# Performance work log

Hardware: AMD Instinct MI355X
Metric: run time of the kernel (lower is better)

The kernel has to match this reference:

```python
"""One layer of a hybrid diffusion / flow-matching backbone over latent tokens with an un-noised context prefix.

Inputs:
  x      (BATCH, SEQ, D_MODEL)      noisy latent tokens, flattened grid (row = t // GRID_W, col = t % GRID_W)
  c      (BATCH, D_MODEL)           per-sample conditioning vector (timestep + pooled condition)
  ctx    (BATCH, CTX_LEN, D_MODEL)  context tokens (no grid, no position)
  c_ctx  (D_MODEL,)                 learned constant modulation vector for context tokens
  + per-layer weights stacked on a leading DEPTH axis.
Output: latent stream (BATCH, SEQ, D_MODEL).

Layer: macaron half-step SwiGLU FFN -> parallel head groups [2-D neighbourhood attention | gated short conv]
       from one combined input projection, concatenated into one output projection -> macaron half-step SwiGLU FFN.
Every sub-layer: pre-RMSNorm + adaLN shift/scale/gate (latent: from c, context: from c_ctx, same linear map).
"""
import jax, jax.numpy as jnp
from jax import lax
import numpy as np

D_MODEL = 2048
BATCH = 1
SEQ = 16384
DEPTH = 1

GRID_W = 64
CTX_LEN = 256
N_HEADS_ATTN = 16
HEAD_DIM = 64
D_ATTN = N_HEADS_ATTN * HEAD_DIM
D_MIX = D_MODEL
D_CONV = D_MIX - D_ATTN
CONV_WIDTH = 3
WIN_H = 8
WIN_W = 16
ROW_BLOCK = 2
D_FF = 5632
ROPE_BASE = 10000.0
EPS = 1e-6
N_MOD = 9
SPLITS = (D_ATTN, 2 * D_ATTN, 3 * D_ATTN, 3 * D_ATTN + D_CONV, 3 * D_ATTN + 2 * D_CONV)
D_IN = 3 * D_ATTN + 3 * D_CONV


def rmsnorm(x, g):
    xf = x.astype(jnp.float32)
    y = xf * lax.rsqrt(jnp.mean(xf * xf, axis=-1, keepdims=True) + EPS)
    return (y * g.astype(jnp.float32)).astype(x.dtype)


def modulate(h, shift, scale):
    return h * (1 + scale) + shift


def ada_mod(cvec, w_ada, b_ada):
    m = jax.nn.silu(cvec) @ w_ada + b_ada
    return jnp.split(m[..., None, :], N_MOD, axis=-1)


def half_ffn(x, mods, g_norm, w_in, w_out):
    shift, scale, gate = mods
    h = modulate(rmsnorm(x, g_norm), shift, scale)
    a, b = jnp.split(h @ w_in, 2, axis=-1)
    return x + 0.5 * gate * ((jax.nn.silu(a) * b) @ w_out)


def heads(t):
    return t.reshape(t.shape[0], t.shape[1], -1, HEAD_DIM)


def _rotate(xa, pos):
    nf = xa.shape[-1] // 2
    inv = ROPE_BASE ** (-jnp.arange(nf, dtype=jnp.float32) / nf)
    ang = pos.astype(jnp.float32)[:, None] * inv[None, :]
    cos = jnp.cos(ang)[None, :, None, :].astype(xa.dtype)
    sin = jnp.sin(ang)[None, :, None, :].astype(xa.dtype)
    x1, x2 = xa[..., :nf], xa[..., nf:]
    return jnp.concatenate([x1 * cos - x2 * sin, x1 * sin + x2 * cos], axis=-1)


def axial_rope(t, pos_r, pos_c):
    half = t.shape[-1] // 2
    return jnp.concatenate([_rotate(t[..., :half], pos_r), _rotate(t[..., half:], pos_c)], axis=-1)


def neighbourhood_attention(q, k, v, k_ctx, v_ctx, rpb, rows):
    B, S, H, Dh = q.shape
    kh = min(WIN_H, rows)
    n_blocks = rows // ROW_BLOCK
    scale = Dh ** -0.5
    qg = q.reshape(B, rows, GRID_W, H, Dh)
    kg = k.reshape(B, rows, GRID_W, H, Dh)
    vg = v.reshape(B, rows, GRID_W, H, Dh)
    cols = np.arange(GRID_W)
    col_start = np.clip(cols - WIN_W // 2, 0, GRID_W - WIN_W)
    col_idx = col_start[:, None] + np.arange(WIN_W)[None, :]
    dc = col_idx - cols[:, None] + (WIN_W - 1)

    def block(bi):
        r = bi * ROW_BLOCK + jnp.arange(ROW_BLOCK)
        rs = jnp.clip(r - kh // 2, 0, rows - kh)
        row_idx = rs[:, None] + jnp.arange(kh)[None, :]
        dr = row_idx - r[:, None] + (WIN_H - 1)
        qb = lax.dynamic_slice_in_dim(qg, bi * ROW_BLOCK, ROW_BLOCK, axis=1)
        kb = kg[:, row_idx][:, :, :, col_idx]
        vb = vg[:, row_idx][:, :, :, col_idx]
        bias = rpb[:, dr[:, None, :, None], dc[None, :, None, :]]
        bias = jnp.transpose(bias, (1, 2, 0, 3, 4))
        s_loc = jnp.einsum('brwhd,brkwjhd->brwhkj', qb, kb) * scale + bias
        s_ctx = jnp.einsum('brwhd,blhd->brwhl', qb, k_ctx) * scale
        s = jnp.concatenate([s_loc.reshape(B, ROW_BLOCK, GRID_W, H, kh * WIN_W), s_ctx], axis=-1)
        p = jax.nn.softmax(s.astype(jnp.float32), axis=-1).astype(v.dtype)
        p_loc = p[..., :kh * WIN_W].reshape(B, ROW_BLOCK, GRID_W, H, kh, WIN_W)
        p_ctx = p[..., kh * WIN_W:]
        return (jnp.einsum('brwhkj,brkwjhd->brwhd', p_loc, vb)
                + jnp.einsum('brwhl,blhd->brwhd', p_ctx, v_ctx))

    out = lax.map(block, jnp.arange(n_blocks))
    return jnp.moveaxis(out, 0, 1).reshape(B, S, H * Dh)


def context_attention(q, k, v):
    B, L, H, Dh = q.shape
    s = jnp.einsum('blhd,bmhd->bhlm', q, k) * (Dh ** -0.5)
    p = jax.nn.softmax(s.astype(jnp.float32), axis=-1).astype(v.dtype)
    return jnp.einsum('bhlm,bmhd->blhd', p, v).reshape(B, L, H * Dh)


def gated_short_conv(bg, cg, u, conv_w, conv_b):
    z = cg * u
    S = z.shape[1]
    pad = CONV_WIDTH // 2
    zp = jnp.pad(z, ((0, 0), (pad, pad), (0, 0)))
    y = conv_b
    for j in range(CONV_WIDTH):
        y = y + zp[:, j:j + S] * conv_w[j]
    return bg * y


def setup_inputs(seed: int = 0) -> dict:
    key = jax.random.key(seed)
    ks = jax.random.split(key, 24)
    f32 = jnp.float32
    L, D = DEPTH, D_MODEL

    def nrm(k, shape, s):
        return jax.random.normal(k, shape, f32) * s

    def gain(k, shape):
        return 1.0 + 0.05 * jax.random.normal(k, shape, f32)

    return {
        "x": nrm(ks[0], (BATCH, SEQ, D), 1.0),
        "c": nrm(ks[1], (BATCH, D), 1.0),
        "ctx": nrm(ks[2], (BATCH, CTX_LEN, D), 1.0),
        "c_ctx": nrm(ks[3], (D,), 1.0),
        "w_ada": nrm(ks[4], (L, D, N_MOD * D), 0.5 * D ** -0.5),
        "b_ada": nrm(ks[5], (L, N_MOD * D), 0.02),
        "ff1_norm": gain(ks[6], (L, D)),
        "ff1_w_in": nrm(ks[7], (L, D, 2 * D_FF), D ** -0.5),
        "ff1_w_out": nrm(ks[8], (L, D_FF, D), D_FF ** -0.5),
        "mix_norm": gain(ks[9], (L, D)),
        "w_in": nrm(ks[10], (L, D, D_IN), D ** -0.5),
        "q_norm": gain(ks[11], (L, HEAD_DIM)),
        "k_norm": gain(ks[12], (L, HEAD_DIM)),
        "rpb": nrm(ks[13], (L, N_HEADS_ATTN, 2 * WIN_H - 1, 2 * WIN_W - 1), 0.1),
        "conv_w": nrm(ks[14], (L, CONV_WIDTH, D_CONV), CONV_WIDTH ** -0.5),
        "conv_b": nrm(ks[15], (L, D_CONV), 0.02),
        "out_norm_attn": gain(ks[16], (L, D_ATTN)),
        "out_norm_conv": gain(ks[17], (L, D_CONV)),
        "w_out": nrm(ks[18], (L, D_MIX, D), D_MIX ** -0.5),
        "ff2_norm": gain(ks[19], (L, D)),
        "ff2_w_in": nrm(ks[20], (L, D, 2 * D_FF), D ** -0.5),
        "ff2_w_out": nrm(ks[21], (L, D_FF, D), D_FF ** -0.5),
    }


def reference(x, c, ctx, c_ctx, w_ada, b_ada, ff1_norm, ff1_w_in, ff1_w_out, mix_norm, w_in,
              q_norm, k_norm, rpb, conv_w, conv_b, out_norm_attn, out_norm_conv, w_out,
              ff2_norm, ff2_w_in, ff2_w_out):
    B, S, _ = x.shape
    rows = S // GRID_W
    pos = jnp.arange(S, dtype=jnp.int32)
    pos_r, pos_c = pos // GRID_W, pos % GRID_W

    for l in range(DEPTH):
        update_ctx = l < DEPTH - 1
        mx = ada_mod(c, w_ada[l], b_ada[l])
        mc = ada_mod(c_ctx[None], w_ada[l], b_ada[l])

        x = half_ffn(x, mx[0:3], ff1_norm[l], ff1_w_in[l], ff1_w_out[l])
        ctx = half_ffn(ctx, mc[0:3], ff1_norm[l], ff1_w_in[l], ff1_w_out[l])

        hx = modulate(rmsnorm(x, mix_norm[l]), mx[3], mx[4])
        hc = modulate(rmsnorm(ctx, mix_norm[l]), mc[3], mc[4])
        q, k, v, bg, cg, u = jnp.split(hx @ w_in[l], SPLITS, axis=-1)
        q = axial_rope(rmsnorm(heads(q), q_norm[l]), pos_r, pos_c)
        k = axial_rope(rmsnorm(heads(k), k_norm[l]), pos_r, pos_c)
        v = heads(v)
        if update_ctx:
            qc, kc, vc, bgc, cgc, uc = jnp.split(hc @ w_in[l], SPLITS, axis=-1)
        else:
            kc, vc = jnp.split(hc @ w_in[l][:, D_ATTN:3 * D_ATTN], 2, axis=-1)
        kc = rmsnorm(heads(kc), k_norm[l])
        vc = heads(vc)

        attn = neighbourhood_attention(q, k, v, kc, vc, rpb[l], rows)
        conv = gated_short_conv(bg, cg, u, conv_w[l], conv_b[l])
        y = jnp.concatenate([rmsnorm(attn, out_norm_attn[l]), rmsnorm(conv, out_norm_conv[l])],
                            axis=-1) @ w_out[l]
        if update_ctx:
            attn_c = context_attention(rmsnorm(heads(qc), q_norm[l]), kc, vc)
            conv_c = gated_short_conv(bgc, cgc, uc, conv_w[l], conv_b[l])
            yc = jnp.concatenate([rmsnorm(attn_c, out_norm_attn[l]), rmsnorm(conv_c, out_norm_conv[l])],
                                 axis=-1) @ w_out[l]
            ctx = ctx + mc[5] * yc
        x = x + mx[5] * y

        x = half_ffn(x, mx[6:9], ff2_norm[l], ff2_w_in[l], ff2_w_out[l])
        if update_ctx:
            ctx = half_ffn(ctx, mc[6:9], ff2_norm[l], ff2_w_in[l], ff2_w_out[l])
    return x
```

## Files before the change

kernel.hip:

```cpp
#include <hip/hip_runtime.h>
#include <cstdio>
#include <cstdint>

#define LAS __attribute__((address_space(3)))
typedef unsigned short bf16_t;
typedef short bf16x8 __attribute__((ext_vector_type(8)));
typedef float f32x4 __attribute__((ext_vector_type(4)));
typedef float f32x16 __attribute__((ext_vector_type(16)));
typedef unsigned u32x4 __attribute__((ext_vector_type(4)));
typedef unsigned u32x2 __attribute__((ext_vector_type(2)));

#ifndef MK_N_LAUNCHES
#define MK_N_LAUNCHES 1
#endif

constexpr int SEQ = 16384, CTX = 256, MT = SEQ + CTX, DM = 2048, FF = 5632, FF2 = 2 * FF, DIN = 6144, DA = 1024, NH = 16;
constexpr int NMOD = 9 * DM;
constexpr float EPS = 1e-6f, LOG2E = 1.4426950408889634f;
constexpr int KSPLIT = 32;

constexpr size_t MiB = 1u << 20;
constexpr size_t WS_MODS = 0;
constexpr size_t WS_ROPE = 256 * 1024;
constexpr size_t WS_MPART = 1 * MiB;
constexpr size_t WS_SSQ = 6 * MiB;
constexpr size_t WS_WT1 = 8 * MiB, WS_WT2 = 52 * MiB, WS_WT3 = 74 * MiB, WS_WT4 = 98 * MiB, WS_WT5 = 106 * MiB, WS_WT6 = 150 * MiB;
constexpr size_t WS_H = 172 * MiB;
constexpr size_t WS_X1 = 237 * MiB;
constexpr size_t WS_G = 367 * MiB;
constexpr size_t WS_Q = 367 * MiB, WS_K = 399 * MiB, WS_VT = 432 * MiB, WS_BG = 465 * MiB, WS_Z = 497 * MiB;
constexpr size_t WS_END = 546 * MiB;

__device__ __forceinline__ unsigned cvt_pk_bf16(float lo, float hi) { unsigned r; asm("v_cvt_pk_bf16_f32 %0, %1, %2" : "=v"(r) : "v"(lo), "v"(hi)); return r; }
__device__ __forceinline__ float bf2f(unsigned short b) { return __builtin_bit_cast(float, (unsigned)b << 16); }
__device__ __forceinline__ float wave_sum(float v) {
#pragma unroll
    for (int o = 1; o < 64; o <<= 1) v += __shfl_xor(v, o);
    return v;
}
__device__ __forceinline__ float silu_f(float a) { return a * __builtin_amdgcn_rcpf(1.0f + __builtin_amdgcn_exp2f(-a * LOG2E)); }

namespace pg8 {
constexpr int BM = 256, BK = 64, HALF = 128, HTB = HALF * BK * 2, STAGE_BYTES = 8 * HTB, NXCD = 8, WGM = 8;
__host__ __device__ __forceinline__ int lds_byte(int r, int c) { const int st = (r >> 4) * 2 + (c >> 5), rr = r & 15, cc = c & 31, ob = rr * 64 + cc * 2; return st * 1024 + (ob ^ (((ob >> 9) & 1) << 5)); }
__host__ __device__ __forceinline__ void stage_rc(int b, int& R, int& C) { const int st = b / 1024, sb = b % 1024, swz = sb ^ (((sb >> 9) & 1) << 5); R = (st >> 1) * 16 + swz / 64; C = (st & 1) * 32 + (swz % 64) / 2; }
__host__ __device__ __forceinline__ int perm32(int rho) { const int n = rho >> 4, i = rho & 15; return 8 * (i >> 2) + 4 * n + (i & 3); }

struct Unit { int pm, pn, kind; const char* pa; const char* pb; };

template <class Epi, class Sched>
__device__ __forceinline__ void gemm_phase(LAS unsigned char* lds, const int K, const Sched& S, const Epi& E) {
    const int tid = threadIdx.x, wid = __builtin_amdgcn_readfirstlane(tid >> 6), lane = tid & 63, wr = wid >> 2, wc = wid & 3, fr = lane & 15, fq = lane >> 4;
    const int nt = K / BK;
    unsigned voffA[2], voffB[2];
#pragma unroll
    for (int i = 0; i < 2; ++i) { int R, C; stage_rc(tid * 16 + i * 8192, R, C); const int Rb = (R & ~31) + perm32(R & 31);
        voffA[i] = (unsigned)(R * K + C) * 2u; voffB[i] = (unsigned)(Rb * K + C) * 2u; }
    const size_t kstep = (size_t)(BK * 2);
    const size_t hstep = (size_t)HALF * K * 2;
    const unsigned ldsw = (unsigned)wid * 1024u;
    const int aoff = lds_byte(wr * 64 + fr, fq * 8), boff = lds_byte(wc * 32 + fr, fq * 8);
#define PG8_SA(b, h) (((b) * 2 + (h)) * HTB)
#define PG8_SB(b, h) ((4 + (b) * 2 + (h)) * HTB)
#define PG8_STAGE(bufoff, gbase, voff) do { _Pragma("unroll") for (int _i = 0; _i < 2; ++_i) \
        __builtin_amdgcn_global_load_lds((const unsigned*)((const char*)(gbase) + (voff)[_i]), (LAS unsigned*)(lds + (bufoff) + ldsw + _i * 8192), 16, 0, 0); } while (0)
#define PG8_LDA(dst, b, h) do { _Pragma("unroll") for (int m = 0; m < 4; ++m) _Pragma("unroll") for (int k = 0; k < 2; ++k) dst[m][k] = *(const LAS bf16x8*)(lds + PG8_SA(b, h) + aoff + m * 2048 + k * 1024); } while (0)
#define PG8_LDB(dst, b, h) do { _Pragma("unroll") for (int n = 0; n < 2; ++n) _Pragma("unroll") for (int k = 0; k < 2; ++k) dst[n][k] = *(const LAS bf16x8*)(lds + PG8_SB(b, h) + boff + n * 2048 + k * 1024); } while (0)
#define PG8_MMA(ai, bj, At, Bt) do { __builtin_amdgcn_s_setprio(1); _Pragma("unroll") for (int m = 0; m < 4; ++m) _Pragma("unroll") for (int n = 0; n < 2; ++n) _Pragma("unroll") for (int k = 0; k < 2; ++k) \
        acc[ai][bj][m][n] = __builtin_amdgcn_mfma_f32_16x16x32_bf16(Bt[n][k], At[m][k], acc[ai][bj][m][n], 0, 0, 0); __builtin_amdgcn_s_setprio(0); } while (0)
#define PG8_WAIT_V(n) asm volatile("s_waitcnt vmcnt(" #n ")" ::: "memory")
#define PG8_WAIT_L(n) asm volatile("s_waitcnt lgkmcnt(" #n ")" ::: "memory")
#define PG8_BAR __builtin_amdgcn_s_barrier()
#define PG8_SCHED __builtin_amdgcn_sched_barrier(0)
    Unit cur, nxt; int ui = 0;
    if (!S.next(0, cur)) return;
    f32x4 acc[2][2][4][2];
#pragma unroll
    for (int a = 0; a < 2; ++a)
#pragma unroll
        for (int b = 0; b < 2; ++b)
#pragma unroll
            for (int m = 0; m < 4; ++m)
#pragma unroll
                for (int n = 0; n < 2; ++n) acc[a][b][m][n] = (f32x4){0.f, 0.f, 0.f, 0.f};
    bf16x8 At[4][2], B0[2][2], B1[2][2];
    const char* cA = cur.pa; const char* cB = cur.pb;
    PG8_STAGE(PG8_SB(0, 0), cB, voffB); PG8_STAGE(PG8_SB(0, 1), cB + hstep, voffB); PG8_STAGE(PG8_SA(0, 0), cA, voffA); PG8_STAGE(PG8_SA(0, 1), cA + hstep, voffA);
    if (wr == 1) PG8_BAR;
    PG8_WAIT_V(2); PG8_BAR;
    PG8_STAGE(PG8_SB(1, 0), cB + kstep, voffB); PG8_STAGE(PG8_SA(1, 0), cA + kstep, voffA); PG8_STAGE(PG8_SB(1, 1), cB + hstep + kstep, voffB);
    PG8_WAIT_V(6); PG8_BAR;
    for (;;) {
        const bool has_next = S.next(ui + 1, nxt);
        const char* nA = has_next ? nxt.pa : cA; const char* nB = has_next ? nxt.pb : cB;
        for (int t = 0; t < nt; t += 2) {
            const bool last = (t == nt - 2);
            const char* a1 = cA + (size_t)(t + 1) * kstep;
            const char* a2 = last ? nA : cA + (size_t)(t + 2) * kstep; const char* b2 = last ? nB : cB + (size_t)(t + 2) * kstep;
            const char* a3 = a2 + kstep; const char* b3 = b2 + kstep;
            PG8_LDB(B0, 0, 0); PG8_LDB(B1, 0, 1); PG8_SCHED; PG8_LDA(At, 0, 0); PG8_STAGE(PG8_SA(1, 1), a1 + hstep, voffA);
            PG8_WAIT_V(8); PG8_WAIT_L(0); PG8_BAR; PG8_MMA(0, 0, At, B0); PG8_MMA(0, 1, At, B1); PG8_BAR; PG8_SCHED;
            PG8_LDA(At, 0, 1); PG8_STAGE(PG8_SB(0, 0), b2, voffB); PG8_STAGE(PG8_SB(0, 1), b2 + hstep, voffB); PG8_STAGE(PG8_SA(0, 0), a2, voffA);
            PG8_WAIT_V(8); PG8_WAIT_L(0); PG8_BAR; PG8_MMA(1, 0, At, B0); PG8_MMA(1, 1, At, B1); PG8_BAR; PG8_SCHED;
            PG8_LDB(B0, 1, 0); PG8_LDB(B1, 1, 1); PG8_SCHED; PG8_LDA(At, 1, 0); PG8_STAGE(PG8_SA(0, 1), a2 + hstep, voffA);
            PG8_WAIT_V(8); PG8_WAIT_L(0); PG8_BAR; PG8_MMA(0, 0, At, B0); PG8_MMA(0, 1, At, B1); PG8_BAR; PG8_SCHED;
            PG8_LDA(At, 1, 1); PG8_STAGE(PG8_SB(1, 0), b3, voffB); PG8_STAGE(PG8_SB(1, 1), b3 + hstep, voffB); PG8_STAGE(PG8_SA(1, 0), a3, voffA);
            PG8_WAIT_V(8); PG8_WAIT_L(0); PG8_BAR; PG8_MMA(1, 0, At, B0); PG8_MMA(1, 1, At, B1); PG8_BAR; PG8_SCHED;
        }
        if (wr == 0) PG8_BAR;
        E(acc, cur, wr, wc, fr, fq);
        if (!has_next) break;
#pragma unroll
        for (int a = 0; a < 2; ++a)
#pragma unroll
            for (int b = 0; b < 2; ++b)
#pragma unroll
                for (int m = 0; m < 4; ++m)
#pragma unroll
                    for (int n = 0; n < 2; ++n) acc[a][b][m][n] = (f32x4){0.f, 0.f, 0.f, 0.f};
        cur = nxt; cA = nA; cB = nB; ++ui;
        if (wr == 1) PG8_BAR;
    }
    PG8_WAIT_V(0);
    PG8_BAR;
#undef PG8_SA
#undef PG8_SB
#undef PG8_STAGE
#undef PG8_LDA
#undef PG8_LDB
#undef PG8_MMA
#undef PG8_WAIT_V
#undef PG8_WAIT_L
#undef PG8_BAR
#undef PG8_SCHED
}
}

enum { KQ = 0, KK = 1, KKCTX = 2, KBG = 3, KZ = 4, KVT = 5 };
struct GSched {
    const char* A; const char* B; int K, nM, nN, nX, mode, G, c;
    __device__ __forceinline__ bool next(int i, pg8::Unit& u) const {
        const int nwg = nM * nN; const long L = (long)i * G + c; if (L >= nwg + nX) return false;
        const size_t tstep = (size_t)256 * K * 2;
        if (L < nwg) {
            int wgid = (int)L; { const int q = nwg / pg8::NXCD, r = nwg % pg8::NXCD, xcd = wgid % pg8::NXCD, off = wgid / pg8::NXCD; wgid = (xcd < r ? xcd * (q + 1) : r * (q + 1) + (xcd - r) * q) + off; }
            const int nig = pg8::WGM * nN, gid = wgid / nig, fm = gid * pg8::WGM, gsz = (nM - fm) < pg8::WGM ? (nM - fm) : pg8::WGM;
            const int pm = fm + ((wgid % nig) % gsz), pi = (wgid % nig) / gsz;
            int pnB = pi, kind = 0;
            if (mode == 3) { pnB = pi < 8 ? pi : pi + 4; kind = pi < 4 ? KQ : pi < 8 ? KK : pi < 12 ? KBG : KZ; }
            u.pm = pm; u.pn = pnB; u.kind = kind; u.pa = A + (size_t)pm * tstep; u.pb = B + (size_t)pnB * tstep;
        } else {
            const int x = (int)(L - nwg);
            if (mode != 3) { u.pm = nM; u.pn = x; u.kind = 0; u.pa = A + (size_t)nM * tstep; u.pb = B + (size_t)x * tstep; }
            else if (x < 4) { u.pm = 64; u.pn = 4 + x; u.kind = KKCTX; u.pa = A + (size_t)64 * tstep; u.pb = B + (size_t)(4 + x) * tstep; }
            else { const int v = x - 4, pmv = v / 65, pnv = v % 65; u.pm = pmv; u.pn = pnv; u.kind = KVT; u.pa = B + (size_t)(8 + pmv) * tstep; u.pb = A + (size_t)pnv * tstep; }
        }
        return true;
    }
};

typedef f32x4 Acc[2][2][4][2];
struct EpiSwiGLU {
    bf16_t* G;
    __device__ __forceinline__ void operator()(const Acc& acc, const pg8::Unit& u, int wr, int wc, int fr, int fq) const {
        const int row0 = u.pm * 256 + wr * 64 + fr, col0 = u.pn * 128 + wc * 32 + 8 * fq;
#pragma unroll
        for (int ai = 0; ai < 2; ++ai)
#pragma unroll
            for (int m = 0; m < 4; ++m) {
                bf16_t* p = G + (size_t)(row0 + ai * 128 + m * 16) * FF + col0;
                const f32x4 a0 = acc[ai][0][m][0], a1 = acc[ai][0][m][1], b0 = acc[ai][1][m][0], b1 = acc[ai][1][m][1];
                u32x4 w;
                w.x = cvt_pk_bf16(silu_f(a0[0]) * b0[0], silu_f(a0[1]) * b0[1]); w.y = cvt_pk_bf16(silu_f(a0[2]) * b0[2], silu_f(a0[3]) * b0[3]);
                w.z = cvt_pk_bf16(silu_f(a1[0]) * b1[0], silu_f(a1[1]) * b1[1]); w.w = cvt_pk_bf16(silu_f(a1[2]) * b1[2], silu_f(a1[3]) * b1[3]);
                *(u32x4*)p = w;
            }
    }
};
struct EpiResid {
    const float* base_x; const float* base_c; float* out; const float* gate_x; const float* gate_c; float s;
    __device__ __forceinline__ void operator()(const Acc& acc, const pg8::Unit& u, int wr, int wc, int fr, int fq) const {
        const bool isc = u.pm >= 64;
        const float* base = isc ? base_c - (size_t)SEQ * DM : base_x; const float* gate = isc ? gate_c : gate_x;
        const int row0 = u.pm * 256 + wr * 64 + fr, col0 = u.pn * 256 + wc * 32 + 8 * fq;
        f32x4 gv[2][2];
#pragma unroll
        for (int bj = 0; bj < 2; ++bj)
#pragma unroll
            for (int n = 0; n < 2; ++n) gv[bj][n] = *(const f32x4*)(gate + col0 + bj * 128 + 4 * n) * s;
#pragma unroll
        for (int ai = 0; ai < 2; ++ai)
#pragma unroll
            for (int m = 0; m < 4; ++m) {
                const size_t off = (size_t)(row0 + ai * 128 + m * 16) * DM + col0;
#pragma unroll
                for (int bj = 0; bj < 2; ++bj)
#pragma unroll
                    for (int n = 0; n < 2; ++n) {
                        const f32x4 b = *(const f32x4*)(base + off + bj * 128 + 4 * n);
                        *(f32x4*)(out + off + bj * 128 + 4 * n) = b + gv[bj][n] * acc[ai][bj][m][n];
                    }
            }
    }
};
struct EpiInProj {
    bf16_t *Q, *Kb, *Vt, *BG, *Z; const float *qn, *kn, *rc, *rs;
    template <bool ROPE> __device__ __forceinline__ void qk(const Acc& acc, int row0, bf16_t* dst, int head, const float* gain, float oscale, int fq) const {
        f32x4 g[2][2];
#pragma unroll
        for (int bj = 0; bj < 2; ++bj)
#pragma unroll
            for (int n = 0; n < 2; ++n) g[bj][n] = *(const f32x4*)(gain + 32 * bj + 16 * n + 4 * fq);
#pragma unroll
        for (int ai = 0; ai < 2; ++ai)
#pragma unroll
            for (int m = 0; m < 4; ++m) {
                const int r = row0 + ai * 128 + m * 16;
                float ss = 0.f;
#pragma unroll
                for (int bj = 0; bj < 2; ++bj)
#pragma unroll
                    for (int n = 0; n < 2; ++n) { const f32x4 v = acc[ai][bj][m][n]; ss += (v[0] * v[0] + v[1] * v[1]) + (v[2] * v[2] + v[3] * v[3]); }
                ss += __shfl_xor(ss, 16); ss += __shfl_xor(ss, 32);
                const float rinv = __builtin_amdgcn_rsqf(ss * (1.0f / 64.0f) + EPS) * oscale;
                bf16_t* p = dst + (size_t)r * DA + head * 64 + 4 * fq;
#pragma unroll
                for (int bj = 0; bj < 2; ++bj) {
                    const f32x4 y0 = acc[ai][bj][m][0] * rinv * g[bj][0], y1 = acc[ai][bj][m][1] * rinv * g[bj][1];
                    f32x4 o1, o2;
                    if (ROPE) { const int pos = bj ? (r & 63) : (r >> 6);
                        const f32x4 C = *(const f32x4*)(rc + pos * 16 + 4 * fq), Sn = *(const f32x4*)(rs + pos * 16 + 4 * fq);
                        o1 = y0 * C - y1 * Sn; o2 = y0 * Sn + y1 * C; }
                    else { o1 = y0; o2 = y1; }
                    u32x2 w1, w2; w1.x = cvt_pk_bf16(o1[0], o1[1]); w1.y = cvt_pk_bf16(o1[2], o1[3]); w2.x = cvt_pk_bf16(o2[0], o2[1]); w2.y = cvt_pk_bf16(o2[2], o2[3]);
                    *(u32x2*)(p + 32 * bj) = w1; *(u32x2*)(p + 32 * bj + 16) = w2;
                }
            }
    }
    __device__ __forceinline__ void operator()(const Acc& acc, const pg8::Unit& u, int wr, int wc, int fr, int fq) const {
        const int row0 = u.pm * 256 + wr * 64 + fr;
        if (u.kind == KQ) { qk<true>(acc, row0, Q, 4 * u.pn + wc, qn, 0.125f * LOG2E, fq); }
        else if (u.kind == KK) { qk<true>(acc, row0, Kb, 4 * (u.pn - 4) + wc, kn, 1.0f, fq); }
        else if (u.kind == KKCTX) { qk<false>(acc, row0, Kb, 4 * (u.pn - 4) + wc, kn, 1.0f, fq); }
        else if (u.kind == KZ) {
            const int col0 = (u.pn - 16) * 128 + wc * 32 + 8 * fq;
#pragma unroll
            for (int ai = 0; ai < 2; ++ai)
#pragma unroll
                for (int m = 0; m < 4; ++m) {
                    const f32x4 z0 = acc[ai][0][m][0] * acc[ai][1][m][0], z1 = acc[ai][0][m][1] * acc[ai][1][m][1];
                    u32x4 w; w.x = cvt_pk_bf16(z0[0], z0[1]); w.y = cvt_pk_bf16(z0[2], z0[3]); w.z = cvt_pk_bf16(z1[0], z1[1]); w.w = cvt_pk_bf16(z1[2], z1[3]);
                    *(u32x4*)(Z + (size_t)(row0 + ai * 128 + m * 16) * DA + col0) = w;
                }
        } else {
            bf16_t* dst; size_t ld; int col0;
            if (u.kind == KBG) { dst = BG; ld = DA; col0 = (u.pn - 12) * 256 + wc * 32 + 8 * fq; }
            else { dst = Vt; ld = MT; col0 = u.pn * 256 + wc * 32 + 8 * fq; }
#pragma unroll
            for (int ai = 0; ai < 2; ++ai)
#pragma unroll
                for (int m = 0; m < 4; ++m)
#pragma unroll
                    for (int bj = 0; bj < 2; ++bj) {
                        const f32x4 v0 = acc[ai][bj][m][0], v1 = acc[ai][bj][m][1];
                        u32x4 w; w.x = cvt_pk_bf16(v0[0], v0[1]); w.y = cvt_pk_bf16(v0[2], v0[3]); w.z = cvt_pk_bf16(v1[0], v1[1]); w.w = cvt_pk_bf16(v1[2], v1[3]);
                        *(u32x4*)(dst + (size_t)(row0 + ai * 128 + m * 16) * ld + col0 + bj * 128) = w;
                    }
        }
    }
};

__device__ __forceinline__ int colmap(int mode, int np) {
    if (mode == 1) { const int tile = np >> 8, w = np & 255; return (w >> 7) * FF + tile * 128 + (w & 127); }
    if (mode == 3) {
        if (np < 2048) { const int base = np & ~1023, rel = np & 1023, tile = rel >> 8, w = rel & 255;
            const int bj = w >> 7, wc = (w >> 5) & 3, fq = (w >> 3) & 3, n = (w >> 2) & 1, e = w & 3;
            return base + 64 * (4 * tile + wc) + 32 * bj + 16 * n + 4 * fq + e; }
        if (np < 4096) return np;
        const int rel = np - 4096, tile = rel >> 8, w = rel & 255; return ((w >> 7) ? 5120 : 4096) + tile * 128 + (w & 127);
    }
    return np;
}
__device__ __forceinline__ void transpose_item(const float* W, int K, int N, bf16_t* Wt, int mode, int item, int lane) {
    const int nblk = N / 32, kb = item / nblk, nb = item % nblk;
    const int ns = lane & 7, kg = lane >> 3, np0 = nb * 32 + 4 * ns, c0 = colmap(mode, np0), k0 = kb * 64 + 8 * kg;
    f32x4 v[8];
#pragma unroll
    for (int j = 0; j < 8; ++j) v[j] = *(const f32x4*)(W + (size_t)(k0 + j) * N + c0);
#pragma unroll
    for (int e = 0; e < 4; ++e) { u32x4 w; w.x = cvt_pk_bf16(v[0][e], v[1][e]); w.y = cvt_pk_bf16(v[2][e], v[3][e]); w.z = cvt_pk_bf16(v[4][e], v[5][e]); w.w = cvt_pk_bf16(v[6][e], v[7][e]);
        *(u32x4*)(Wt + (size_t)(np0 + e) * K + k0) = w; }
}
__device__ __forceinline__ void ada_item(const float* wada, const float* cvec, const float* cctx, float* part, int item, int lane) {
    const int ks = item / 72, cc = item % 72;
    const float sx = silu_f(cvec[ks * 64 + lane]), sc = silu_f(cctx[ks * 64 + lane]);
    f32x4 ax = {0.f, 0.f, 0.f, 0.f}, ac = {0.f, 0.f, 0.f, 0.f};
    const float* wp = wada + (size_t)(ks * 64) * NMOD + cc * 256 + 4 * lane;
#pragma unroll 16
    for (int k = 0; k < 64; ++k) { const f32x4 w = *(const f32x4*)(wp + (size_t)k * NMOD);
        const float a = __builtin_bit_cast(float, __builtin_amdgcn_readlane(__builtin_bit_cast(int, sx), k)), b = __builtin_bit_cast(float, __builtin_amdgcn_readlane(__builtin_bit_cast(int, sc), k));
        ax += w * a; ac += w * b; }
    *(f32x4*)(part + (size_t)(ks * 2 + 0) * NMOD + cc * 256 + 4 * lane) = ax;
    *(f32x4*)(part + (size_t)(ks * 2 + 1) * NMOD + cc * 256 + 4 * lane) = ac;
}
__device__ __forceinline__ void norm_rows(const float* src_x, const float* src_c, int nrows, bf16_t* H, const float* g, const float* mods, int ishift, int iscale, int gw, int ngw, int lane) {
    for (int m = gw; m < nrows; m += ngw) {
        const bool isc = m >= SEQ;
        const float* src = isc ? src_c + (size_t)(m - SEQ) * DM : src_x + (size_t)m * DM; const float* md = mods + (isc ? NMOD : 0);
        f32x4 v[8]; float ss = 0.f;
#pragma unroll
        for (int j = 0; j < 8; ++j) { v[j] = *(const f32x4*)(src + 4 * lane + 256 * j); ss += (v[j][0] * v[j][0] + v[j][1] * v[j][1]) + (v[j][2] * v[j][2] + v[j][3] * v[j][3]); }
        const float rinv = __builtin_amdgcn_rsqf(wave_sum(ss) * (1.0f / DM) + EPS);
#pragma unroll
        for (int j = 0; j < 8; ++j) { const int c = 4 * lane + 256 * j;
            const f32x4 gg = *(const f32x4*)(g + c), sc = *(const f32x4*)(md + iscale * DM + c), sh = *(const f32x4*)(md + ishift * DM + c);
            const f32x4 h = v[j] * rinv * gg * (sc + 1.0f) + sh;
            u32x2 w; w.x = cvt_pk_bf16(h[0], h[1]); w.y = cvt_pk_bf16(h[2], h[3]);
            *(u32x2*)(H + (size_t)m * DM + c) = w; }
    }
}

__device__ __forceinline__ void attn_unit(int u, const bf16_t* Q, const bf16_t* Kb, const bf16_t* Vt, const float* rpb, bf16_t* Y, float* ssq, LAS float* tab, int lane) {
    const int h = u >> 9, tile = u & 511, rp = tile >> 2, cg = tile & 3;
    const int ql = lane & 31, hi = lane >> 5;
    const int r0 = 2 * rp, qr = r0 + (ql >> 4), qc = 16 * cg + (ql & 15), qtok = qr * 64 + qc;
    for (int i = lane; i < 465; i += 64) tab[64 + i] = rpb[h * 465 + i] * LOG2E;
    bf16x8 qf[4];
#pragma unroll
    for (int c = 0; c < 4; ++c) qf[c] = *(const bf16x8*)(Q + (size_t)qtok * DA + h * 64 + 16 * c + 8 * hi);
    const int rs_q = min(max(qr - 4, 0), 248), cs_q = min(max(qc - 8, 0), 48);
    const int rs0 = min(max(r0 - 4, 0), 248), rs1 = min(max(r0 - 3, 0), 248);
    const int nblk = 8 + ((rs1 != rs0) ? 9 : 8);
    const int kc0 = min(max(16 * cg - 8, 0), 32);
    const int kap = (ql & 19) | ((ql & 4) << 1) | ((ql & 8) >> 1);
    const bf16_t* kbase = Kb + (size_t)kap * DA + h * 64 + 8 * hi;
    const bf16_t* vbase = Vt + (size_t)(h * 64 + ql) * MT + 8 * hi;
    f32x16 o0, o1;
#pragma unroll
    for (int i = 0; i < 16; ++i) { o0[i] = 0.f; o1[i] = 0.f; }
    float mrun = -1e30f, lrun = 0.f;
    asm volatile("s_waitcnt lgkmcnt(0)" ::: "memory");
    bf16x8 kf[4], vf[4], kn[4], vn[4];
    { const int tok0 = SEQ;
#pragma unroll
      for (int c = 0; c < 4; ++c) kn[c] = *(const bf16x8*)(kbase + (size_t)tok0 * DA + 16 * c);
#pragma unroll
      for (int d = 0; d < 2; ++d)
#pragma unroll
          for (int t = 0; t < 2; ++t) vn[d * 2 + t] = *(const bf16x8*)(vbase + (size_t)(32 * d) * MT + tok0 + 16 * t); }
    for (int b = 0; b < nblk; ++b) {
#pragma unroll
        for (int c = 0; c < 4; ++c) { kf[c] = kn[c]; vf[c] = vn[c]; }
        if (b + 1 < nblk) { const int bn = b + 1; const int tok0 = bn < 8 ? SEQ + 32 * bn : (rs0 + bn - 8) * 64 + kc0;
#pragma unroll
            for (int c = 0; c < 4; ++c) kn[c] = *(const bf16x8*)(kbase + (size_t)tok0 * DA + 16 * c);
#pragma unroll
            for (int d = 0; d < 2; ++d)
#pragma unroll
                for (int t = 0; t < 2; ++t) vn[d * 2 + t] = *(const bf16x8*)(vbase + (size_t)(32 * d) * MT + tok0 + 16 * t); }
        f32x16 s;
#pragma unroll
        for (int i = 0; i < 16; ++i) s[i] = 0.f;
#pragma unroll
        for (int c = 0; c < 4; ++c) s = __builtin_amdgcn_mfma_f32_32x32x16_bf16(kf[c], qf[c], s, 0, 0, 0);
        if (b >= 8) {
            const int kr = rs0 + b - 8;
            const bool row_ok = (kr >= rs_q) && (kr < rs_q + 8);
            const int lo = cs_q - kc0 - 8 * hi;
            const int bi = 64 + (kr - qr + 7) * 31 + (kc0 + 8 * hi - qc + 15);
#pragma unroll
            for (int i = 0; i < 16; ++i) { const int j = 16 * (i >> 3) + 4 * ((i >> 2) & 1) + (i & 3);
                const bool ok = row_ok && (j >= lo) && (j < lo + 16);
                const float bias = tab[bi + j];
                s[i] = ok ? s[i] + bias : -1e30f; }
        }
        float bm = s[0];
#pragma unroll
        for (int i = 1; i < 16; ++i) bm = fmaxf(bm, s[i]);
        bm = fmaxf(bm, __shfl_xor(bm, 32));
        const float mnew = fmaxf(mrun, bm), alpha = __builtin_amdgcn_exp2f(mrun - mnew);
        mrun = mnew;
        float ps = 0.f;
#pragma unroll
        for (int i = 0; i < 16; ++i) { s[i] = __builtin_amdgcn_exp2f(s[i] - mnew); ps += s[i]; }
        lrun = lrun * alpha + ps;
#pragma unroll
        for (int i = 0; i < 16; ++i) { o0[i] *= alpha; o1[i] *= alpha; }
        u32x4 p0, p1;
        p0.x = cvt_pk_bf16(s[0], s[1]); p0.y = cvt_pk_bf16(s[2], s[3]); p0.z = cvt_pk_bf16(s[4], s[5]); p0.w = cvt_pk_bf16(s[6], s[7]);
        p1.x = cvt_pk_bf16(s[8], s[9]); p1.y = cvt_pk_bf16(s[10], s[11]); p1.z = cvt_pk_bf16(s[12], s[13]); p1.w = cvt_pk_bf16(s[14], s[15]);
        const bf16x8 pb0 = __builtin_bit_cast(bf16x8, p0), pb1 = __builtin_bit_cast(bf16x8, p1);
        o0 = __builtin_amdgcn_mfma_f32_32x32x16_bf16(vf[0], pb0, o0, 0, 0, 0);
        o0 = __builtin_amdgcn_mfma_f32_32x32x16_bf16(vf[1], pb1, o0, 0, 0, 0);
        o1 = __builtin_amdgcn_mfma_f32_32x32x16_bf16(vf[2], pb0, o1, 0, 0, 0);
        o1 = __builtin_amdgcn_mfma_f32_32x32x16_bf16(vf[3], pb1, o1, 0, 0, 0);
    }
    const float ltot = lrun + __shfl_xor(lrun, 32), inv = 1.0f / ltot;
    float sq = 0.f;
    bf16_t* yp = Y + (size_t)qtok * DM + h * 64 + 4 * hi;
#pragma unroll
    for (int a = 0; a < 4; ++a) {
        const float x0 = o0[4 * a] * inv, x1 = o0[4 * a + 1] * inv, x2 = o0[4 * a + 2] * inv, x3 = o0[4 * a + 3] * inv;
        const float y0 = o1[4 * a] * inv, y1 = o1[4 * a + 1] * inv, y2 = o1[4 * a + 2] * inv, y3 = o1[4 * a + 3] * inv;
        sq += (x0 * x0 + x1 * x1) + (x2 * x2 + x3 * x3) + (y0 * y0 + y1 * y1) + (y2 * y2 + y3 * y3);
        u32x2 w0, w1; w0.x = cvt_pk_bf16(x0, x1); w0.y = cvt_pk_bf16(x2, x3); w1.x = cvt_pk_bf16(y0, y1); w1.y = cvt_pk_bf16(y2, y3);
        *(u32x2*)(yp + 8 * a) = w0; *(u32x2*)(yp + 32 + 8 * a) = w1;
    }
    sq += __shfl_xor(sq, 32);
    if (hi == 0) ssq[h * SEQ + qtok] = sq;
}

__device__ __forceinline__ void conv_rows(const bf16_t* BG, const bf16_t* Z, const float* cw, const float* cb, const float* gc, bf16_t* Y, int gw, int ngw, int lane) {
    for (int t = gw; t < SEQ; t += ngw) {
        float val[16]; float ss = 0.f;
#pragma unroll
        for (int hf = 0; hf < 2; ++hf) {
            const int ch = 512 * hf + 8 * lane;
            const bf16x8 bg = *(const bf16x8*)(BG + (size_t)t * DA + ch), z1 = *(const bf16x8*)(Z + (size_t)t * DA + ch);
            bf16x8 z0 = {0, 0, 0, 0, 0, 0, 0, 0}, z2 = {0, 0, 0, 0, 0, 0, 0, 0};
            if (t > 0) z0 = *(const bf16x8*)(Z + (size_t)(t - 1) * DA + ch);
            if (t < SEQ - 1) z2 = *(const bf16x8*)(Z + (size_t)(t + 1) * DA + ch);
#pragma unroll
            for (int q4 = 0; q4 < 2; ++q4) {
                const f32x4 w0 = *(const f32x4*)(cw + ch + 4 * q4), w1 = *(const f32x4*)(cw + DA + ch + 4 * q4), w2 = *(const f32x4*)(cw + 2 * DA + ch + 4 * q4), bb = *(const f32x4*)(cb + ch + 4 * q4);
#pragma unroll
                for (int e = 0; e < 4; ++e) { const int i = 4 * q4 + e;
                    const float y = bb[e] + w0[e] * bf2f((unsigned short)z0[i]) + w1[e] * bf2f((unsigned short)z1[i]) + w2[e] * bf2f((unsigned short)z2[i]);
                    const float cv = bf2f((unsigned short)bg[i]) * y; val[8 * hf + i] = cv; ss += cv * cv; }
            }
        }
        const float rinv = __builtin_amdgcn_rsqf(wave_sum(ss) * (1.0f / DA) + EPS);
#pragma unroll
        for (int hf = 0; hf < 2; ++hf) {
            const int ch = 512 * hf + 8 * lane;
            const f32x4 g0 = *(const f32x4*)(gc + ch), g1 = *(const f32x4*)(gc + ch + 4);
            u32x4 w; w.x = cvt_pk_bf16(val[8 * hf + 0] * rinv * g0[0], val[8 * hf + 1] * rinv * g0[1]); w.y = cvt_pk_bf16(val[8 * hf + 2] * rinv * g0[2], val[8 * hf + 3] * rinv * g0[3]);
            w.z = cvt_pk_bf16(val[8 * hf + 4] * rinv * g1[0], val[8 * hf + 5] * rinv * g1[1]); w.w = cvt_pk_bf16(val[8 * hf + 6] * rinv * g1[2], val[8 * hf + 7] * rinv * g1[3]);
            *(u32x4*)(Y + (size_t)t * DM + DA + ch) = w;
        }
    }
}
__device__ __forceinline__ void ynorm_rows(bf16_t* Y, const float* ssq, const float* ga, int gw, int ngw, int lane) {
    for (int t = gw; t < SEQ; t += ngw) {
        const float part = lane < NH ? ssq[lane * SEQ + t] : 0.f;
        const float rinv = __builtin_amdgcn_rsqf(wave_sum(part) * (1.0f / DA) + EPS);
#pragma unroll
        for (int hf = 0; hf < 2; ++hf) {
            const int ch = 512 * hf + 8 * lane;
            const bf16x8 a = *(const bf16x8*)(Y + (size_t)t * DM + ch);
            const f32x4 g0 = *(const f32x4*)(ga + ch), g1 = *(const f32x4*)(ga + ch + 4);
            u32x4 w; w.x = cvt_pk_bf16(bf2f((unsigned short)a[0]) * rinv * g0[0], bf2f((unsigned short)a[1]) * rinv * g0[1]); w.y = cvt_pk_bf16(bf2f((unsigned short)a[2]) * rinv * g0[2], bf2f((unsigned short)a[3]) * rinv * g0[3]);
            w.z = cvt_pk_bf16(bf2f((unsigned short)a[4]) * rinv * g1[0], bf2f((unsigned short)a[5]) * rinv * g1[1]); w.w = cvt_pk_bf16(bf2f((unsigned short)a[6]) * rinv * g1[2], bf2f((unsigned short)a[7]) * rinv * g1[3]);
            *(u32x4*)(Y + (size_t)t * DM + ch) = w;
        }
    }
}

constexpr int NPHASE = 13;
constexpr int LDS_BYTES = 147456;
struct Args { const float* in[22]; float* out; unsigned char* ws; int ph_lo, ph_hi; };

__global__ void __launch_bounds__(512, 2) fwd(Args a) {
    extern __shared__ __attribute__((aligned(16))) unsigned char lds_raw[];
    LAS unsigned char* lds = (LAS unsigned char*)lds_raw;
    const int tid = threadIdx.x, lane = tid & 63, wave = __builtin_amdgcn_readfirstlane(tid >> 6);
    const int G = gridDim.x, bx = blockIdx.x;
    const int vcu = (G % 8 == 0) ? (bx % 8) * (G / 8) + bx / 8 : bx;
    const int gw = vcu * 8 + wave, ngw = G * 8;
    unsigned char* ws = a.ws;
    const float *x = a.in[0], *cvec = a.in[1], *ctx = a.in[2], *cctx = a.in[3], *wada = a.in[4], *bada = a.in[5], *ff1n = a.in[6], *ff1wi = a.in[7], *ff1wo = a.in[8],
                *mixn = a.in[9], *win = a.in[10], *qn = a.in[11], *kn = a.in[12], *rpb = a.in[13], *convw = a.in[14], *convb = a.in[15], *ona = a.in[16], *onc = a.in[17],
                *wout = a.in[18], *ff2n = a.in[19], *ff2wi = a.in[20], *ff2wo = a.in[21];
    float* mods = (float*)(ws + WS_MODS); float* ropec = (float*)(ws + WS_ROPE); float* ropes = ropec + 256 * 16; float* mpart = (float*)(ws + WS_MPART); float* ssq = (float*)(ws + WS_SSQ);
    bf16_t *Wt1 = (bf16_t*)(ws + WS_WT1), *Wt2 = (bf16_t*)(ws + WS_WT2), *Wt3 = (bf16_t*)(ws + WS_WT3), *Wt4 = (bf16_t*)(ws + WS_WT4), *Wt5 = (bf16_t*)(ws + WS_WT5), *Wt6 = (bf16_t*)(ws + WS_WT6);
    bf16_t *H = (bf16_t*)(ws + WS_H), *Gb = (bf16_t*)(ws + WS_G), *Qb = (bf16_t*)(ws + WS_Q), *Kb = (bf16_t*)(ws + WS_K), *Vt = (bf16_t*)(ws + WS_VT), *BG = (bf16_t*)(ws + WS_BG), *Zb = (bf16_t*)(ws + WS_Z);
    float* X1 = (float*)(ws + WS_X1);
    const int lo = a.ph_lo, hi = a.ph_hi;
#define IN(k) (lo <= (k) && (k) < hi)
#define SEAM(k) do { if (IN(k) && IN((k) + 1)) __ockl_grid_sync(); } while (0)

    if (IN(0)) {
        constexpr int I_ADA = KSPLIT * 72, I_1 = (DM / 64) * (FF2 / 32), I_2 = (FF / 64) * (DM / 32), I_3 = (DM / 64) * (DIN / 32), I_4 = (DM / 64) * (DM / 32);
        constexpr int NIT = I_ADA + 2 * (I_1 + I_2) + I_3 + I_4;
        for (int it = gw; it < NIT; it += ngw) {
            int r = it;
            if (r < I_ADA) { ada_item(wada, cvec, cctx, mpart, r, lane); continue; } r -= I_ADA;
            if (r < I_1) { transpose_item(ff1wi, DM, FF2, Wt1, 1, r, lane); continue; } r -= I_1;
            if (r < I_2) { transpose_item(ff1wo, FF, DM, Wt2, 0, r, lane); continue; } r -= I_2;
            if (r < I_3) { transpose_item(win, DM, DIN, Wt3, 3, r, lane); continue; } r -= I_3;
            if (r < I_4) { transpose_item(wout, DM, DM, Wt4, 0, r, lane); continue; } r -= I_4;
            if (r < I_1) { transpose_item(ff2wi, DM, FF2, Wt5, 1, r, lane); continue; } r -= I_1;
            transpose_item(ff2wo, FF, DM, Wt6, 0, r, lane);
        }
    }
    SEAM(0);
    if (IN(1)) {
        const int gt = bx * 512 + tid;
        if (gt < 2 * NMOD / 4) { const int v = gt / (NMOD / 4), j = (gt % (NMOD / 4)) * 4;
            f32x4 s = *(const f32x4*)(bada + j);
            for (int ks = 0; ks < KSPLIT; ++ks) s += *(const f32x4*)(mpart + (size_t)(ks * 2 + v) * NMOD + j);
            *(f32x4*)(mods + v * NMOD + j) = s; }
        else if (gt < 2 * NMOD / 4 + 4096) { const int idx = gt - 2 * NMOD / 4, pos = idx >> 4, i = idx & 15;
            const int i3 = i & 3; const float base4 = i3 == 0 ? 1.0f : i3 == 1 ? 0.5623413251903491f : i3 == 2 ? 0.31622776601683794f : 0.1778279410038923f;
            const int i2 = i >> 2; const float dec = i2 == 0 ? 1.0f : i2 == 1 ? 0.1f : i2 == 2 ? 0.01f : 0.001f;
            const float inv = base4 * dec;
            const float angf = (float)pos * inv;
            const double ang = (double)angf;
            const double r = ang - 6.283185307179586 * __builtin_rint(ang * 0.15915494309189535);
            const double r2 = r * r; double sn = r, cs = 1.0, ts = r, tc = 1.0;
#pragma unroll
            for (int k = 1; k <= 12; ++k) { tc = -tc * r2 / (double)((2 * k - 1) * (2 * k)); cs += tc; ts = -ts * r2 / (double)((2 * k) * (2 * k + 1)); sn += ts; }
            ropec[idx] = (float)cs; ropes[idx] = (float)sn; }
    }
    SEAM(1);
    if (IN(2)) norm_rows(x, ctx, MT, H, ff1n, mods, 0, 1, gw, ngw, lane);
    SEAM(2);
    if (IN(3)) { GSched S{(const char*)H, (const char*)Wt1, DM, 64, 44, 44, 0, G, bx}; EpiSwiGLU E{Gb}; pg8::gemm_phase(lds, DM, S, E); }
    SEAM(3);
    if (IN(4)) { GSched S{(const char*)Gb, (const char*)Wt2, FF, 64, 8, 8, 0, G, bx}; EpiResid E{x, ctx, X1, mods + 2 * DM, mods + NMOD + 2 * DM, 0.5f}; pg8::gemm_phase(lds, FF, S, E); }
    SEAM(4);
    if (IN(5)) norm_rows(X1, X1 + (size_t)SEQ * DM, MT, H, mixn, mods, 3, 4, gw, ngw, lane);
    SEAM(5);
    if (IN(6)) { GSched S{(const char*)H, (const char*)Wt3, DM, 64, 20, 4 + 4 * 65, 3, G, bx}; EpiInProj E{Qb, Kb, Vt, BG, Zb, qn, kn, ropec, ropes}; pg8::gemm_phase(lds, DM, S, E); }
    SEAM(6);
    if (IN(7)) {
        LAS float* tab = (LAS float*)(lds + wave * 4096);
        for (int u = gw; u < NH * 512; u += ngw) attn_unit(u, Qb, Kb, Vt, rpb, H, ssq, tab, lane);
        conv_rows(BG, Zb, convw, convb, onc, H, gw, ngw, lane);
    }
    SEAM(7);
    if (IN(8)) ynorm_rows(H, ssq, ona, gw, ngw, lane);
    SEAM(8);
    if (IN(9)) { GSched S{(const char*)H, (const char*)Wt4, DM, 64, 8, 0, 0, G, bx}; EpiResid E{X1, X1, X1, mods + 5 * DM, mods + 5 * DM, 1.0f}; pg8::gemm_phase(lds, DM, S, E); }
    SEAM(9);
    if (IN(10)) norm_rows(X1, X1, SEQ, H, ff2n, mods, 6, 7, gw, ngw, lane);
    SEAM(10);
    if (IN(11)) { GSched S{(const char*)H, (const char*)Wt5, DM, 64, 44, 0, 0, G, bx}; EpiSwiGLU E{Gb}; pg8::gemm_phase(lds, DM, S, E); }
    SEAM(11);
    if (IN(12)) { GSched S{(const char*)Gb, (const char*)Wt6, FF, 64, 8, 0, 0, G, bx}; EpiResid E{X1, X1, a.out, mods + 8 * DM, mods + 8 * DM, 0.5f}; pg8::gemm_phase(lds, FF, S, E); }
#undef IN
#undef SEAM
}

extern "C" void kernel_launch(void* const* d_in, const int* in_sizes, int n_in, void* d_out, int out_size, void* d_ws, size_t ws_size, hipStream_t stream) {
    static int grid = 0;
    if (grid == 0) {
        if (n_in != 22 || out_size != SEQ * DM || ws_size < WS_END) { fprintf(stderr, "kernel_launch: unexpected shapes (n_in %d out %d ws %zu)\n", n_in, out_size, ws_size); grid = -1; return; }
        int dev = 0, cus = 0, per_cu = 0;
        if (hipGetDevice(&dev) != hipSuccess || hipDeviceGetAttribute(&cus, hipDeviceAttributeMultiprocessorCount, dev) != hipSuccess) { grid = -1; return; }
        if (hipFuncSetAttribute((const void*)fwd, hipFuncAttributeMaxDynamicSharedMemorySize, LDS_BYTES) != hipSuccess) { fprintf(stderr, "kernel_launch: hipFuncSetAttribute failed\n"); grid = -1; return; }
        if (hipOccupancyMaxActiveBlocksPerMultiprocessor(&per_cu, (const void*)fwd, 512, LDS_BYTES) != hipSuccess || per_cu < 1) { fprintf(stderr, "kernel_launch: occupancy query says %d\n", per_cu); per_cu = 1; }
        (void)hipGetLastError();
        grid = cus;
    }
    if (grid < 0) return;
    Args a{};
    for (int i = 0; i < 22; ++i) a.in[i] = (const float*)d_in[i];
    a.out = (float*)d_out; a.ws = (unsigned char*)d_ws;
    if (MK_N_LAUNCHES == 1) {
        a.ph_lo = 0; a.ph_hi = NPHASE;
        void* args[] = {&a};
        hipError_t e = hipLaunchCooperativeKernel((const void*)fwd, dim3(grid), dim3(512), args, LDS_BYTES, stream);
        if (e != hipSuccess) fprintf(stderr, "cooperative launch failed: %s (grid %d)\n", hipGetErrorString(e), grid);
    } else {
        for (int p = 0; p < NPHASE; ++p) { a.ph_lo = p; a.ph_hi = p + 1; hipLaunchKernelGGL(fwd, dim3(grid), dim3(512), LDS_BYTES, stream, a); }
    }
}
```

Measured before the change: 3.204 ms.

## Replace grid syncs with hierarchical per-XCD atomic barrier and add phase-repeat probe

```diff
diff --git a/kernel.hip b/kernel.hip
--- a/kernel.hip
+++ b/kernel.hip
@@ -10,6 +10,10 @@
 typedef unsigned u32x4 __attribute__((ext_vector_type(4)));
 typedef unsigned u32x2 __attribute__((ext_vector_type(2)));
 
+#ifndef PROBE_MASK
+#define PROBE_MASK 0
+#endif
+#define REP(k) ((((PROBE_MASK) >> (k)) & 1) ? 2 : 1)
 #ifndef MK_N_LAUNCHES
 #define MK_N_LAUNCHES 1
 #endif
@@ -23,6 +27,7 @@
 constexpr size_t WS_MODS = 0;
 constexpr size_t WS_ROPE = 256 * 1024;
 constexpr size_t WS_MPART = 1 * MiB;
+constexpr size_t WS_BAR = 512 * 1024;
 constexpr size_t WS_SSQ = 6 * MiB;
 constexpr size_t WS_WT1 = 8 * MiB, WS_WT2 = 52 * MiB, WS_WT3 = 74 * MiB, WS_WT4 = 98 * MiB, WS_WT5 = 106 * MiB, WS_WT6 = 150 * MiB;
 constexpr size_t WS_H = 172 * MiB;
@@ -456,6 +461,68 @@
     }
 }
 
+
+#define XB_TMO      128
+#define XB_XCNT(j)  (256  + 64 * (j))
+#define XB_XSUB(j)  (1280 + 64 * (j))
+#define XB_XGEN(j)  (2304 + 64 * (j))
+#define XB_TOP      3328
+#define XB_TOPGEN   3392
+#define XCD_BAR_WORDS 3456
+#define XB_SPIN_CAP (1u << 18)
+__device__ __forceinline__ unsigned xb_ld(unsigned* p)              { return __hip_atomic_load(p, __ATOMIC_RELAXED, __HIP_MEMORY_SCOPE_AGENT); }
+__device__ __forceinline__ unsigned xb_add(unsigned* p, unsigned v) { return __hip_atomic_fetch_add(p, v, __ATOMIC_RELAXED, __HIP_MEMORY_SCOPE_AGENT); }
+__device__ __forceinline__ unsigned xb_xcc_id() { return (unsigned)__builtin_amdgcn_s_getreg((3 << 11) | 20) & 0xFu; }
+#define XB_SPIN(cond, bar) do { unsigned _sp = 0; while (cond) { __builtin_amdgcn_s_sleep(1); \
+    if ((++_sp & 255u) == 0u) { if (xb_ld(&(bar)[XB_TMO])) break; if (_sp > XB_SPIN_CAP) { atomicAdd(&(bar)[XB_TMO], 1u); break; } } } } while (0)
+struct XcdBarrier { unsigned* bar; unsigned x; volatile LAS unsigned* st; };
+__device__ __forceinline__ XcdBarrier xcd_barrier_post(unsigned* bar, volatile LAS unsigned* st) {
+    XcdBarrier b; b.bar = bar; b.x = xb_xcc_id(); b.st = st;
+    if (threadIdx.x == 0) (void)xb_add(&bar[XB_XCNT(b.x)], 1u);
+    return b;
+}
+__device__ __forceinline__ void xcd_barrier_complete(unsigned* bar, unsigned x, unsigned& nloc, unsigned& nx) {
+    const unsigned G = gridDim.x * gridDim.y * gridDim.z;
+    unsigned sum, cnt, mine, sp = 0u;
+    for (;;) {
+        sum = 0u; cnt = 0u; mine = 0u;
+#pragma unroll
+        for (unsigned j = 0; j < 16; ++j) { const unsigned c = xb_ld(&bar[XB_XCNT(j)]); sum += c; cnt += (c > 0u) ? 1u : 0u; mine = (j == x) ? c : mine; }
+        if (sum == G) break;
+        __builtin_amdgcn_s_sleep(1);
+        if ((++sp & 255u) == 0u) { if (xb_ld(&bar[XB_TMO])) break; if (sp > XB_SPIN_CAP) { atomicAdd(&bar[XB_TMO], 1u); break; } }
+    }
+    nloc = mine > 0u ? mine : 1u; nx = cnt > 0u ? cnt : 1u;
+}
+__device__ __forceinline__ void xcd_barrier(const XcdBarrier& b) {
+    asm volatile("s_waitcnt vmcnt(0)" ::: "memory");
+    __syncthreads();
+    if (threadIdx.x == 0) {
+        unsigned* bar = b.bar;
+        __builtin_amdgcn_s_waitcnt(0);
+        unsigned nloc = b.st[0], nx = b.st[1];
+        if (nloc == 0u) { xcd_barrier_complete(bar, b.x, nloc, nx); b.st[0] = nloc; b.st[1] = nx; }
+        const unsigned old = xb_add(&bar[XB_XSUB(b.x)], 1u);
+        const unsigned gen = old / nloc;
+        if (old + 1u == (gen + 1u) * nloc) {
+            __builtin_amdgcn_fence(__ATOMIC_RELEASE, "agent");
+            asm volatile("s_waitcnt vmcnt(0)" ::: "memory");
+            const unsigned og = xb_add(&bar[XB_TOP], 1u);
+            const unsigned tg = og / nx;
+            if (og + 1u == (tg + 1u) * nx) xb_add(&bar[XB_TOPGEN], 1u);
+            else XB_SPIN(xb_ld(&bar[XB_TOPGEN]) == tg, bar);
+            __builtin_amdgcn_fence(__ATOMIC_ACQUIRE, "agent");
+            xb_add(&bar[XB_XGEN(b.x)], 1u);
+            asm volatile("s_waitcnt vmcnt(0)" ::: "memory");
+        } else {
+            XB_SPIN(xb_ld(&bar[XB_XGEN(b.x)]) == gen, bar);
+            __builtin_amdgcn_fence(__ATOMIC_ACQUIRE, "agent");
+            asm volatile("s_waitcnt vmcnt(0)" ::: "memory");
+        }
+    }
+    __syncthreads();
+}
+
 constexpr int NPHASE = 13;
 constexpr int LDS_BYTES = 147456;
 struct Args { const float* in[22]; float* out; unsigned char* ws; int ph_lo, ph_hi; };
@@ -476,10 +543,15 @@
     bf16_t *H = (bf16_t*)(ws + WS_H), *Gb = (bf16_t*)(ws + WS_G), *Qb = (bf16_t*)(ws + WS_Q), *Kb = (bf16_t*)(ws + WS_K), *Vt = (bf16_t*)(ws + WS_VT), *BG = (bf16_t*)(ws + WS_BG), *Zb = (bf16_t*)(ws + WS_Z);
     float* X1 = (float*)(ws + WS_X1);
     const int lo = a.ph_lo, hi = a.ph_hi;
+    volatile LAS unsigned* MISC = (volatile LAS unsigned*)(lds + 131072 + 320);
+    if (tid < 32) MISC[tid] = 0u;
+    __syncthreads();
+    unsigned* barw = (unsigned*)(ws + WS_BAR);
+    XcdBarrier bar; bar.bar = barw; bar.x = 0; bar.st = MISC + 8;
 #define IN(k) (lo <= (k) && (k) < hi)
-#define SEAM(k) do { if (IN(k) && IN((k) + 1)) __ockl_grid_sync(); } while (0)
-
-    if (IN(0)) {
+#define SEAM(k) do { if (IN(k) && IN((k) + 1)) xcd_barrier(bar); } while (0)
+
+    if (IN(0)) for (int rep = 0; rep < REP(0); ++rep) {
         constexpr int I_ADA = KSPLIT * 72, I_1 = (DM / 64) * (FF2 / 32), I_2 = (FF / 64) * (DM / 32), I_3 = (DM / 64) * (DIN / 32), I_4 = (DM / 64) * (DM / 32);
         constexpr int NIT = I_ADA + 2 * (I_1 + I_2) + I_3 + I_4;
         for (int it = gw; it < NIT; it += ngw) {
@@ -493,8 +565,13 @@
             transpose_item(ff2wo, FF, DM, Wt6, 0, r, lane);
         }
     }
-    SEAM(0);
-    if (IN(1)) {
+    if (IN(0) && IN(1)) {
+        if (bx == 0) for (int i = tid; i < XCD_BAR_WORDS; i += 512) __hip_atomic_store(barw + i, 0u, __ATOMIC_RELAXED, __HIP_MEMORY_SCOPE_AGENT);
+        asm volatile("s_waitcnt vmcnt(0)" ::: "memory");
+        __ockl_grid_sync();
+        bar = xcd_barrier_post(barw, MISC + 8);
+    }
+    if (IN(1)) for (int rep = 0; rep < REP(1); ++rep) {
         const int gt = bx * 512 + tid;
         if (gt < 2 * NMOD / 4) { const int v = gt / (NMOD / 4), j = (gt % (NMOD / 4)) * 4;
             f32x4 s = *(const f32x4*)(bada + j);
@@ -513,31 +590,31 @@
             ropec[idx] = (float)cs; ropes[idx] = (float)sn; }
     }
     SEAM(1);
-    if (IN(2)) norm_rows(x, ctx, MT, H, ff1n, mods, 0, 1, gw, ngw, lane);
+    if (IN(2)) for (int rep = 0; rep < REP(2); ++rep) norm_rows(x, ctx, MT, H, ff1n, mods, 0, 1, gw, ngw, lane);
     SEAM(2);
-    if (IN(3)) { GSched S{(const char*)H, (const char*)Wt1, DM, 64, 44, 44, 0, G, bx}; EpiSwiGLU E{Gb}; pg8::gemm_phase(lds, DM, S, E); }
+    if (IN(3)) for (int rep = 0; rep < REP(3); ++rep) { GSched S{(const char*)H, (const char*)Wt1, DM, 64, 44, 44, 0, G, bx}; EpiSwiGLU E{Gb}; pg8::gemm_phase(lds, DM, S, E); }
     SEAM(3);
-    if (IN(4)) { GSched S{(const char*)Gb, (const char*)Wt2, FF, 64, 8, 8, 0, G, bx}; EpiResid E{x, ctx, X1, mods + 2 * DM, mods + NMOD + 2 * DM, 0.5f}; pg8::gemm_phase(lds, FF, S, E); }
+    if (IN(4)) for (int rep = 0; rep < REP(4); ++rep) { GSched S{(const char*)Gb, (const char*)Wt2, FF, 64, 8, 8, 0, G, bx}; EpiResid E{x, ctx, X1, mods + 2 * DM, mods + NMOD + 2 * DM, 0.5f}; pg8::gemm_phase(lds, FF, S, E); }
     SEAM(4);
-    if (IN(5)) norm_rows(X1, X1 + (size_t)SEQ * DM, MT, H, mixn, mods, 3, 4, gw, ngw, lane);
+    if (IN(5)) for (int rep = 0; rep < REP(5); ++rep) norm_rows(X1, X1 + (size_t)SEQ * DM, MT, H, mixn, mods, 3, 4, gw, ngw, lane);
     SEAM(5);
-    if (IN(6)) { GSched S{(const char*)H, (const char*)Wt3, DM, 64, 20, 4 + 4 * 65, 3, G, bx}; EpiInProj E{Qb, Kb, Vt, BG, Zb, qn, kn, ropec, ropes}; pg8::gemm_phase(lds, DM, S, E); }
+    if (IN(6)) for (int rep = 0; rep < REP(6); ++rep) { GSched S{(const char*)H, (const char*)Wt3, DM, 64, 20, 4 + 4 * 65, 3, G, bx}; EpiInProj E{Qb, Kb, Vt, BG, Zb, qn, kn, ropec, ropes}; pg8::gemm_phase(lds, DM, S, E); }
     SEAM(6);
-    if (IN(7)) {
+    if (IN(7)) for (int rep = 0; rep < REP(7); ++rep) {
         LAS float* tab = (LAS float*)(lds + wave * 4096);
         for (int u = gw; u < NH * 512; u += ngw) attn_unit(u, Qb, Kb, Vt, rpb, H, ssq, tab, lane);
         conv_rows(BG, Zb, convw, convb, onc, H, gw, ngw, lane);
     }
     SEAM(7);
-    if (IN(8)) ynorm_rows(H, ssq, ona, gw, ngw, lane);
+    if (IN(8)) for (int rep = 0; rep < REP(8); ++rep) ynorm_rows(H, ssq, ona, gw, ngw, lane);
     SEAM(8);
-    if (IN(9)) { GSched S{(const char*)H, (const char*)Wt4, DM, 64, 8, 0, 0, G, bx}; EpiResid E{X1, X1, X1, mods + 5 * DM, mods + 5 * DM, 1.0f}; pg8::gemm_phase(lds, DM, S, E); }
+    if (IN(9)) for (int rep = 0; rep < REP(9); ++rep) { GSched S{(const char*)H, (const char*)Wt4, DM, 64, 8, 0, 0, G, bx}; EpiResid E{X1, X1, X1, mods + 5 * DM, mods + 5 * DM, 1.0f}; pg8::gemm_phase(lds, DM, S, E); }
     SEAM(9);
-    if (IN(10)) norm_rows(X1, X1, SEQ, H, ff2n, mods, 6, 7, gw, ngw, lane);
+    if (IN(10)) for (int rep = 0; rep < REP(10); ++rep) norm_rows(X1, X1, SEQ, H, ff2n, mods, 6, 7, gw, ngw, lane);
     SEAM(10);
-    if (IN(11)) { GSched S{(const char*)H, (const char*)Wt5, DM, 64, 44, 0, 0, G, bx}; EpiSwiGLU E{Gb}; pg8::gemm_phase(lds, DM, S, E); }
+    if (IN(11)) for (int rep = 0; rep < REP(11); ++rep) { GSched S{(const char*)H, (const char*)Wt5, DM, 64, 44, 0, 0, G, bx}; EpiSwiGLU E{Gb}; pg8::gemm_phase(lds, DM, S, E); }
     SEAM(11);
-    if (IN(12)) { GSched S{(const char*)Gb, (const char*)Wt6, FF, 64, 8, 0, 0, G, bx}; EpiResid E{X1, X1, a.out, mods + 8 * DM, mods + 8 * DM, 0.5f}; pg8::gemm_phase(lds, FF, S, E); }
+    if (IN(12)) for (int rep = 0; rep < REP(12); ++rep) { GSched S{(const char*)Gb, (const char*)Wt6, FF, 64, 8, 0, 0, G, bx}; EpiResid E{X1, X1, a.out, mods + 8 * DM, mods + 8 * DM, 0.5f}; pg8::gemm_phase(lds, FF, S, E); }
 #undef IN
 #undef SEAM
 }
```

After: 2.942 ms. -8.2%, faster.
